# Kernel tuning notes

Hardware: AMD Instinct MI355X
Metric: run time of the kernel (lower is better)

## Reference

```python
"""Hybrid bidirectional encoder block: parallel gated branches (Griffin-style merge).

One layer (DEPTH=1):
  h  = RMSNorm(x)
  P  = h @ W_in   -> columns partitioned into [q | k | v | ssm-input | attn-gate | ssm-gate]
  A  = windowed GQA (|i-j| <= 128, learned per-head sink logit, partial rotary) on q,k,v
  S  = bidirectional S5 (32 groups x 16 channels, 64-dim complex diagonal state per group,
       ZOH, associative scan per direction, directions summed), Re(C h) + D u, GELU + GLU
  x  = x + W_out( sigmoid(g_attn) * (A @ W_attn_branch) + sigmoid(g_ssm) * (S @ W_ssm_branch) )
  x  = x + SwiGLU(RMSNorm(x))
  y  = RMSNorm_final(x)
Input x: (BATCH, SEQ, D_MODEL) float32. Output: (BATCH, SEQ, D_MODEL).
"""
import math
import jax, jax.numpy as jnp
from jax import lax

D_MODEL = 1024
BATCH = 8
SEQ = 4096
DEPTH = 1

N_HEADS = 8
N_KV_HEADS = 2
HEAD_DIM = 64
GQA_GROUP = N_HEADS // N_KV_HEADS
ATTN_WIDTH = N_HEADS * HEAD_DIM
KV_WIDTH = N_KV_HEADS * HEAD_DIM
ROPE_DIM = HEAD_DIM // 4
ROPE_THETA = 500000.0
WINDOW = 128
BLOCK = 128
SSM_GROUP_CH = 16
SSM_WIDTH = D_MODEL // 2
SSM_GROUPS = SSM_WIDTH // SSM_GROUP_CH
SSM_STATE = 64
D_FF = -(-8 * D_MODEL // (3 * 256)) * 256
IN_COLS = ATTN_WIDTH + 2 * KV_WIDTH + SSM_WIDTH + 2 * D_MODEL
SPLITS = [ATTN_WIDTH, ATTN_WIDTH + KV_WIDTH, ATTN_WIDTH + 2 * KV_WIDTH,
          ATTN_WIDTH + 2 * KV_WIDTH + SSM_WIDTH,
          ATTN_WIDTH + 2 * KV_WIDTH + SSM_WIDTH + D_MODEL]
RMS_EPS = 1e-6
NEG_INF = -1e30


def rmsnorm(x, g):
    xf = x.astype(jnp.float32)
    xf = xf * lax.rsqrt(jnp.mean(xf * xf, axis=-1, keepdims=True) + RMS_EPS)
    return (xf * g.astype(jnp.float32)).astype(x.dtype)


def rope_tables(seq_len):
    pos = jnp.arange(seq_len, dtype=jnp.float32)
    inv_freq = ROPE_THETA ** (-jnp.arange(0, ROPE_DIM, 2, dtype=jnp.float32) / ROPE_DIM)
    ang = pos[:, None] * inv_freq[None, :]
    return jnp.cos(ang)[:, None, :], jnp.sin(ang)[:, None, :]


def partial_rope(t, cos, sin):
    t = t.astype(jnp.float32)
    r, rest = t[..., :ROPE_DIM], t[..., ROPE_DIM:]
    r1, r2 = r[..., :ROPE_DIM // 2], r[..., ROPE_DIM // 2:]
    rot = jnp.concatenate([r1 * cos - r2 * sin, r2 * cos + r1 * sin], axis=-1)
    return jnp.concatenate([rot, rest], axis=-1)


def windowed_gqa(q, k, v, sink):
    """q: (B,L,H,dh), k,v: (B,L,Hkv,dh), sink: (H,). Bidirectional band |i-j|<=WINDOW."""
    b, L = q.shape[0], q.shape[1]
    nb = L // BLOCK
    qb = q.reshape(b, nb, BLOCK, N_KV_HEADS, GQA_GROUP, HEAD_DIM)
    pad = ((0, 0), (1, 1), (0, 0), (0, 0), (0, 0))
    kp = jnp.pad(k.reshape(b, nb, BLOCK, N_KV_HEADS, HEAD_DIM), pad)
    vp = jnp.pad(v.astype(jnp.float32).reshape(b, nb, BLOCK, N_KV_HEADS, HEAD_DIM), pad)
    kw = jnp.concatenate([kp[:, :-2], kp[:, 1:-1], kp[:, 2:]], axis=2)
    vw = jnp.concatenate([vp[:, :-2], vp[:, 1:-1], vp[:, 2:]], axis=2)
    scores = jnp.einsum('bnqkgd,bnskd->bnkgqs', qb, kw) * (HEAD_DIM ** -0.5)
    blk = jnp.arange(nb)[:, None, None]
    qpos = blk * BLOCK + jnp.arange(BLOCK)[None, :, None]
    kpos = (blk - 1) * BLOCK + jnp.arange(3 * BLOCK)[None, None, :]
    valid = (jnp.abs(qpos - kpos) <= WINDOW) & (kpos >= 0) & (kpos < L)
    scores = jnp.where(valid[None, :, None, None], scores, NEG_INF)
    s = sink.astype(jnp.float32).reshape(N_KV_HEADS, GQA_GROUP)[None, None, :, :, None, None]
    m = jnp.maximum(jnp.max(scores, axis=-1, keepdims=True), s)
    p = jnp.exp(scores - m)
    p = p / (jnp.sum(p, axis=-1, keepdims=True) + jnp.exp(s - m))
    out = jnp.einsum('bnkgqs,bnskd->bnqkgd', p, vw)
    return out.reshape(b, L, ATTN_WIDTH)


def s5_scan(u, lam_re, lam_im, log_dt, b_re, b_im):
    """One direction. u: (B,L,G,16) float32 -> complex state (B,L,G,P)."""
    L = u.shape[1]
    lam = lax.complex(lam_re.astype(jnp.float32), lam_im.astype(jnp.float32))
    dt = jnp.exp(log_dt.astype(jnp.float32))[:, None]
    lam_bar = jnp.exp(lam * dt)
    b_bar = ((lam_bar - 1.0) / lam)[..., None] * lax.complex(b_re.astype(jnp.float32),
                                                             b_im.astype(jnp.float32))
    bu = jnp.einsum('blgh,gph->blgp', u.astype(jnp.complex64), b_bar)
    a = jnp.broadcast_to(lam_bar, (1, L) + lam_bar.shape)

    def combine(c1, c2):
        a1, x1 = c1
        a2, x2 = c2
        return a1 * a2, a2 * x1 + x2

    _, h = lax.associative_scan(combine, (a, bu), axis=1)
    return h


def bidirectional_s5(u, lam_re, lam_im, log_dt, b_re, b_im, c_re, c_im, d, w_glu):
    """u: (B,L,SSM_WIDTH). Separate decay/step/input params per direction (index 0 fwd, 1 bwd)."""
    b, L = u.shape[0], u.shape[1]
    ug = u.astype(jnp.float32).reshape(b, L, SSM_GROUPS, SSM_GROUP_CH)
    h_f = s5_scan(ug, lam_re[0], lam_im[0], log_dt[0], b_re[0], b_im[0])
    h_b = s5_scan(ug[:, ::-1], lam_re[1], lam_im[1], log_dt[1], b_re[1], b_im[1])[:, ::-1]
    c = lax.complex(c_re.astype(jnp.float32), c_im.astype(jnp.float32))
    y = jnp.einsum('blgp,ghp->blgh', h_f + h_b, c).real + d.astype(jnp.float32) * ug
    y = jax.nn.gelu(y.reshape(b, L, SSM_WIDTH)).astype(u.dtype)
    return y * jax.nn.sigmoid(y @ w_glu)


def setup_inputs(seed: int = 0) -> dict:
    key = jax.random.key(seed)
    ks = jax.random.split(key, 24)
    nrm = lambda k, shape, scale: jax.random.normal(k, shape, jnp.float32) * scale
    Ls, G, P, H = DEPTH, SSM_GROUPS, SSM_STATE, SSM_GROUP_CH
    lam_im_init = jnp.pi * jnp.arange(P, dtype=jnp.float32)
    return {
        "x": jax.random.normal(ks[0], (BATCH, SEQ, D_MODEL), jnp.float32),
        "norm1_g": 1.0 + nrm(ks[1], (Ls, D_MODEL), 0.02),
        "w_in": nrm(ks[2], (Ls, D_MODEL, IN_COLS), D_MODEL ** -0.5),
        "attn_sink": nrm(ks[3], (Ls, N_HEADS), 0.5),
        "ssm_lambda_re": -0.5 + nrm(ks[4], (Ls, 2, G, P), 0.01),
        "ssm_lambda_im": lam_im_init + nrm(ks[5], (Ls, 2, G, P), 0.01),
        "ssm_log_dt": jax.random.uniform(ks[6], (Ls, 2, G), jnp.float32,
                                         math.log(1e-3), math.log(1e-1)),
        "ssm_b_re": nrm(ks[7], (Ls, 2, G, P, H), (2.0 * H) ** -0.5),
        "ssm_b_im": nrm(ks[8], (Ls, 2, G, P, H), (2.0 * H) ** -0.5),
        "ssm_c_re": nrm(ks[9], (Ls, G, H, P), (2.0 * P) ** -0.5),
        "ssm_c_im": nrm(ks[10], (Ls, G, H, P), (2.0 * P) ** -0.5),
        "ssm_d": nrm(ks[11], (Ls, G, H), 1.0),
        "w_glu": nrm(ks[12], (Ls, SSM_WIDTH, SSM_WIDTH), SSM_WIDTH ** -0.5),
        "w_attn_branch": nrm(ks[13], (Ls, ATTN_WIDTH, D_MODEL), ATTN_WIDTH ** -0.5),
        "w_ssm_branch": nrm(ks[14], (Ls, SSM_WIDTH, D_MODEL), SSM_WIDTH ** -0.5),
        "w_out": nrm(ks[15], (Ls, D_MODEL, D_MODEL), D_MODEL ** -0.5),
        "norm2_g": 1.0 + nrm(ks[16], (Ls, D_MODEL), 0.02),
        "w_ffn_gate": nrm(ks[17], (Ls, D_MODEL, D_FF), D_MODEL ** -0.5),
        "w_ffn_up": nrm(ks[18], (Ls, D_MODEL, D_FF), D_MODEL ** -0.5),
        "w_ffn_down": nrm(ks[19], (Ls, D_FF, D_MODEL), D_FF ** -0.5),
        "norm_f_g": 1.0 + nrm(ks[20], (D_MODEL,), 0.02),
    }


def reference(x, norm1_g, w_in, attn_sink, ssm_lambda_re, ssm_lambda_im, ssm_log_dt,
              ssm_b_re, ssm_b_im, ssm_c_re, ssm_c_im, ssm_d, w_glu, w_attn_branch,
              w_ssm_branch, w_out, norm2_g, w_ffn_gate, w_ffn_up, w_ffn_down, norm_f_g):
    b, L, _ = x.shape
    cos, sin = rope_tables(L)
    for layer in range(DEPTH):
        h = rmsnorm(x, norm1_g[layer])
        proj = h @ w_in[layer]
        q, k, v, u, g_attn, g_ssm = jnp.split(proj, SPLITS, axis=-1)
        q = partial_rope(q.reshape(b, L, N_HEADS, HEAD_DIM), cos, sin)
        k = partial_rope(k.reshape(b, L, N_KV_HEADS, HEAD_DIM), cos, sin)
        v = v.reshape(b, L, N_KV_HEADS, HEAD_DIM)
        attn = windowed_gqa(q, k, v, attn_sink[layer]).astype(x.dtype)
        ssm = bidirectional_s5(u, ssm_lambda_re[layer], ssm_lambda_im[layer], ssm_log_dt[layer],
                               ssm_b_re[layer], ssm_b_im[layer], ssm_c_re[layer],
                               ssm_c_im[layer], ssm_d[layer], w_glu[layer])
        merged = (jax.nn.sigmoid(g_attn) * (attn @ w_attn_branch[layer])
                  + jax.nn.sigmoid(g_ssm) * (ssm @ w_ssm_branch[layer]))
        x = x + merged @ w_out[layer]
        h2 = rmsnorm(x, norm2_g[layer])
        x = x + (jax.nn.silu(h2 @ w_ffn_gate[layer]) * (h2 @ w_ffn_up[layer])) @ w_ffn_down[layer]
    return rmsnorm(x, norm_f_g)
```

## Files before the change

kernel.hip:

```cpp
#include <hip/hip_runtime.h>
#include <hip/hip_cooperative_groups.h>
#include <cstdio>
#include <cstdint>
namespace cg = cooperative_groups;

#ifndef MK_RANGES
#define MK_RANGES {0, 11}
#endif
#ifndef MK_PER_PHASE
#define MK_PER_PHASE 0
#endif

#define LAS __attribute__((address_space(3)))
typedef unsigned short bf16_t;
typedef short bf16x8 __attribute__((ext_vector_type(8)));
typedef float f32x4 __attribute__((ext_vector_type(4)));
typedef float f32x2 __attribute__((ext_vector_type(2)));
typedef float f32x16 __attribute__((ext_vector_type(16)));
typedef unsigned u32x4 __attribute__((ext_vector_type(4)));
typedef unsigned u32x2 __attribute__((ext_vector_type(2)));
typedef __bf16 bf2_t __attribute__((ext_vector_type(2)));
#define DI __device__ __forceinline__

constexpr int NTOK = 32768, DM = 1024, SEQ = 4096, INC = 3328, DFF = 2816;
constexpr int CH = 32;
constexpr int NROW = NTOK / CH;
constexpr int UCK = 768;
constexpr float RMS_EPS = 1e-6f;

constexpr size_t MiB = 1u << 20;
constexpr size_t WS_WINT = 0;
constexpr size_t WS_SWIN = WS_WINT + (size_t)INC * DM * 2;
constexpr size_t WS_BT2 = WS_SWIN + (size_t)32 * 256 * 512 * 2;
constexpr size_t WS_WGLUT = WS_BT2 + (size_t)32 * 512 * 768 * 2;
constexpr size_t WS_BTCAT = WS_WGLUT + (size_t)512 * 512 * 2;
constexpr size_t WS_WOT = WS_BTCAT + (size_t)DM * DM * 2;
constexpr size_t WS_BTFFN = WS_WOT + (size_t)DM * DM * 2;
constexpr size_t WS_WDT = WS_BTFFN + (size_t)2 * DFF * DM * 2;
constexpr size_t WS_ROPE = WS_WDT + (size_t)DM * DFF * 2;
constexpr size_t WS_LAMT = WS_ROPE + (size_t)SEQ * 16 * 4;
constexpr size_t WS_SSQ1 = WS_LAMT + (size_t)32 * 2 * 64 * 2 * 4;
constexpr size_t WS_SSQ2 = WS_SSQ1 + (size_t)NTOK * 16 * 4;
constexpr size_t WS_BAR = WS_SSQ2 + (size_t)NTOK * 16 * 4;
constexpr size_t WS_WEND = WS_BAR + 4 * 3456 * 4 + 1024;
static_assert(WS_WEND <= 72 * MiB, "weights region");
constexpr size_t WS_H1 = 72 * MiB;
constexpr size_t WS_AS = WS_H1;
constexpr size_t WS_Q = 136 * MiB;
constexpr size_t WS_YG = WS_Q;
constexpr size_t WS_K = 168 * MiB;
constexpr size_t WS_V = 176 * MiB;
constexpr size_t WS_UCAT = 184 * MiB;
constexpr size_t WS_MG = WS_UCAT;
constexpr size_t WS_F = 232 * MiB;
constexpr size_t WS_GA = 264 * MiB;
constexpr size_t WS_GS = 328 * MiB;
constexpr size_t WS_XB = 392 * MiB;
constexpr size_t WS_HMID = 72 * MiB;
constexpr size_t WS_END = 456 * MiB;
static_assert(WS_HMID + (size_t)NTOK * DFF * 2 <= WS_GA, "hmid overlay");

constexpr int LDS_BYTES = 147456;

DI unsigned pk_bf16(float lo, float hi) { f32x2 v = {lo, hi}; bf2_t b = __builtin_convertvector(v, bf2_t); return __builtin_bit_cast(unsigned, b); }
DI float bf_lo(unsigned u) { return __uint_as_float(u << 16); }
DI float bf_hi(unsigned u) { return __uint_as_float(u & 0xffff0000u); }
DI u32x4 pack8(const f32x4& a, const f32x4& b) { u32x4 w; w.x = pk_bf16(a[0], a[1]); w.y = pk_bf16(a[2], a[3]); w.z = pk_bf16(b[0], b[1]); w.w = pk_bf16(b[2], b[3]); return w; }
DI void unpack8(const u32x4& w, f32x4& a, f32x4& b) { a[0] = bf_lo(w.x); a[1] = bf_hi(w.x); a[2] = bf_lo(w.y); a[3] = bf_hi(w.y); b[0] = bf_lo(w.z); b[1] = bf_hi(w.z); b[2] = bf_lo(w.w); b[3] = bf_hi(w.w); }
DI float sigmoid_f(float x) { return __builtin_amdgcn_rcpf(1.0f + __expf(-x)); }
DI float gelu_tanh(float x) { const float t = 1.5957691216f * (x + 0.044715f * x * x * x); return x * sigmoid_f(t); }
DI float wave_sum(float v) {
#pragma unroll
    for (int o = 1; o < 64; o <<= 1) v += __shfl_xor(v, o);
    return v;
}

namespace pg8 {
constexpr int BM = 256, BK = 64, HALF = 128, HTB = HALF * BK * 2, NXCD = 8, WGM = 8;
DI int lds_byte(int r, int c) { const int st = (r >> 4) * 2 + (c >> 5), rr = r & 15, cc = c & 31, ob = rr * 64 + cc * 2; return st * 1024 + (ob ^ (((ob >> 9) & 1) << 5)); }
DI void stage_rc(int b, int& R, int& C) { const int st = b / 1024, sb = b % 1024, swz = sb ^ (((sb >> 9) & 1) << 5); R = (st >> 1) * 16 + swz / 64; C = (st & 1) * 32 + (swz % 64) / 2; }
DI int perm32(int rho) { const int n = rho >> 4, i = rho & 15; return 8 * (i >> 2) + 4 * n + (i & 3); }

struct Unit { int pm, pn, kh; };
struct Gemm { const bf16_t* A; const bf16_t* Bt; int lda, ldb, K, ksubA; int kofsA, kofsB; };

DI int xcd_remap(int wgid, int nwg) { const int q = nwg / NXCD, r = nwg % NXCD, xcd = wgid % NXCD, off = wgid / NXCD; return (xcd < r ? xcd * (q + 1) : r * (q + 1) + (xcd - r) * q) + off; }
struct StaticOrder {
    int nM, nN, nwg, G, c, pair;
    DI void init(int nM_, int nN_, int G_, int c_, int pair_ = 0) { nM = nM_; nN = nN_; nwg = nM * nN; G = G_; c = c_; pair = pair_; }
    DI bool next(int i, Unit& u) const {
        const long L = (long)(pair ? (i >> 1) : i) * G + c; if (L >= nwg) return false;
        u.kh = pair ? (i & 1) : 0;
        const int wgid = xcd_remap((int)L, nwg);
        const int nig = WGM * nN, gid = wgid / nig, fm = gid * WGM, gsz = (nM - fm) < WGM ? (nM - fm) : WGM;
        u.pm = fm + ((wgid % nig) % gsz); u.pn = (wgid % nig) / gsz; return true;
    }
};
struct GroupOrder {
    int gm, gn, nwg, G, c;
    DI void init(int ngrp, int gm_, int gn_, int G_, int c_) { gm = gm_; gn = gn_; nwg = ngrp * gm * gn; G = G_; c = c_; }
    DI bool next(int i, Unit& u) const {
        const long L = (long)i * G + c; if (L >= nwg) return false;
        u.kh = 0;
        const int wgid = xcd_remap((int)L, nwg);
        const int per = gm * gn, g = wgid / per, r = wgid % per;
        u.pm = g * gm + (r % gm); u.pn = g * gn + (r / gm); return true;
    }
};

typedef f32x4 Acc[2][2][4][2];

template <class Epi, class Sched>
DI void gemm_phase(LAS unsigned char* lds, const Gemm g, const Sched& S, const Epi& E) {
    const int tid = threadIdx.x, wid = __builtin_amdgcn_readfirstlane(tid >> 6), lane = tid & 63, wr = wid >> 2, wc = wid & 3, fr = lane & 15, fq = lane >> 4;
    const int K = g.K, nt = K / BK;
    unsigned voffA[2], voffB[2];
#pragma unroll
    for (int i = 0; i < 2; ++i) { int R, C; stage_rc(tid * 16 + i * 8192, R, C); const int Rb = (R & ~31) + perm32(R & 31);
        voffA[i] = (unsigned)(R * g.lda + (C >> 4) * g.ksubA + (C & 15)) * 2u; voffB[i] = (unsigned)(Rb * g.ldb + C) * 2u; }
    const size_t kstepA = (size_t)g.ksubA * 8, kstepB = (size_t)(BK * 2);
    const size_t hstepA = (size_t)HALF * g.lda * 2, hstepB = (size_t)HALF * g.ldb * 2;
// ... 237 lines not shown
                for (int bj = 0; bj < 2; ++bj) w[ai][m][bj] = *(const u32x4*)(Gs + (size_t)(row0 + ai * 128 + m * 16) * DM + col0 + bj * 128);
        __builtin_amdgcn_sched_barrier(0);
#pragma unroll
        for (int ai = 0; ai < 2; ++ai)
#pragma unroll
            for (int m = 0; m < 4; ++m)
#pragma unroll
                for (int bj = 0; bj < 2; ++bj) {
                    const size_t o = (size_t)(row0 + ai * 128 + m * 16) * DM + col0 + bj * 128;
                    f32x4 s0, s1; unpack8(w[ai][m][bj], s0, s1);
                    f32x4 v0 = acc[ai][bj][m][0], v1 = acc[ai][bj][m][1];
#pragma unroll
                    for (int j = 0; j < 4; ++j) { v0[j] *= fmaxf(s0[j], 1e-30f); v1[j] *= fmaxf(s1[j], 1e-30f); }
                    *(u32x4*)(Mg + o) = pack8(v0, v1);
                }
    }
};
template <bool IN_BF> struct EpiRes {
    static constexpr int MID = 0;
    const float* xi; const bf16_t* xib; bf16_t* xb; float* ssq;
    DI void operator()(Acc& acc, const Unit& u, int wr, int wc, int fr, int fq) const {
        const int row0 = u.pm * 256 + wr * 64 + fr, col0 = u.pn * 256 + wc * 32 + 8 * fq;
#pragma unroll
        for (int ai = 0; ai < 2; ++ai) {
            f32x4 xv[4][2][2];
            if (IN_BF) {
                u32x4 w[4][2];
#pragma unroll
                for (int m = 0; m < 4; ++m)
#pragma unroll
                    for (int bj = 0; bj < 2; ++bj) w[m][bj] = *(const u32x4*)(xib + (size_t)(row0 + ai * 128 + m * 16) * DM + col0 + bj * 128);
                __builtin_amdgcn_sched_barrier(0);
#pragma unroll
                for (int m = 0; m < 4; ++m)
#pragma unroll
                    for (int bj = 0; bj < 2; ++bj) unpack8(w[m][bj], xv[m][bj][0], xv[m][bj][1]);
            } else {
#pragma unroll
                for (int m = 0; m < 4; ++m)
#pragma unroll
                    for (int bj = 0; bj < 2; ++bj) { const float* p = xi + (size_t)(row0 + ai * 128 + m * 16) * DM + col0 + bj * 128; xv[m][bj][0] = *(const f32x4*)p; xv[m][bj][1] = *(const f32x4*)(p + 4); }
                __builtin_amdgcn_sched_barrier(0);
            }
#pragma unroll
            for (int m = 0; m < 4; ++m) {
                const int row = row0 + ai * 128 + m * 16; float ss = 0.f;
#pragma unroll
                for (int bj = 0; bj < 2; ++bj) {
                    const size_t o = (size_t)row * DM + col0 + bj * 128;
                    const f32x4 v0 = xv[m][bj][0] + acc[ai][bj][m][0], v1 = xv[m][bj][1] + acc[ai][bj][m][1];
                    *(u32x4*)(xb + o) = pack8(v0, v1);
                    ss += (v0[0] * v0[0] + v0[1] * v0[1]) + (v0[2] * v0[2] + v0[3] * v0[3]) + (v1[0] * v1[0] + v1[1] * v1[1]) + (v1[2] * v1[2] + v1[3] * v1[3]);
                }
                ss += __shfl_xor(ss, 16); ss += __shfl_xor(ss, 32);
                if (fq == 0) ssq[(size_t)row * 16 + u.pn * 4 + wc] = ss;
            }
        }
    }
};
struct EpiFfn1 {
    static constexpr int MID = 0;
    const float* ssq; bf16_t* hmid;
    DI void operator()(Acc& acc, const Unit& u, int wr, int wc, int fr, int fq) const {
        const int row0 = u.pm * 256 + wr * 64 + fr, col0 = u.pn * 128 + wc * 32 + 8 * fq;
        f32x4 qv[2][4];
#pragma unroll
        for (int ai = 0; ai < 2; ++ai)
#pragma unroll
            for (int m = 0; m < 4; ++m) qv[ai][m] = *((const f32x4*)(ssq + (size_t)(row0 + ai * 128 + m * 16) * 16) + fq);
        __builtin_amdgcn_sched_barrier(0);
#pragma unroll
        for (int ai = 0; ai < 2; ++ai)
#pragma unroll
            for (int m = 0; m < 4; ++m) {
                const int row = row0 + ai * 128 + m * 16;
                float tot = (qv[ai][m][0] + qv[ai][m][1]) + (qv[ai][m][2] + qv[ai][m][3]);
                tot += __shfl_xor(tot, 16); tot += __shfl_xor(tot, 32);
                const float rs = 1.0f / sqrtf(tot * (1.0f / DM) + RMS_EPS);
                f32x4 v0, v1;
#pragma unroll
                for (int j = 0; j < 4; ++j) {
                    const float g0 = rs * acc[ai][0][m][0][j], g1 = rs * acc[ai][0][m][1][j];
                    v0[j] = g0 * sigmoid_f(g0) * (rs * acc[ai][1][m][0][j]); v1[j] = g1 * sigmoid_f(g1) * (rs * acc[ai][1][m][1][j]);
                }
                *(u32x4*)(hmid + (size_t)row * DFF + col0) = pack8(v0, v1);
            }
    }
};

DI void tr_item(const float* W, int K, int N, bf16_t* WT, int ldt, int koff, int mode, const float* scale, LAS float* scr, int item, int lane) {
    const int nblk = N / 32, kb = item / nblk, nb = item % nblk, k0 = 64 * kb, n0 = 32 * nb;
    float wv[32];
#pragma unroll
    for (int i = 0; i < 32; ++i) { const int kk = 2 * i + (lane >> 5); wv[i] = __builtin_nontemporal_load(W + (size_t)(k0 + kk) * N + n0 + (lane & 31)); }
    float sv = 1.0f; if (scale) sv = scale[k0 + lane];
#pragma unroll
    for (int i = 0; i < 32; ++i) { const int kk = 2 * i + (lane >> 5); const float w = wv[i] * __shfl(sv, kk); scr[kk * 33 + (lane & 31)] = w; }
    asm volatile("s_waitcnt lgkmcnt(0)" ::: "memory");
    const int c = lane & 7;
#pragma unroll
    for (int j = 0; j < 4; ++j) { const int n = (lane >> 3) + 8 * j; const LAS float* s = scr + (8 * c) * 33 + n;
        u32x4 o; o.x = pk_bf16(s[0 * 33], s[1 * 33]); o.y = pk_bf16(s[2 * 33], s[3 * 33]); o.z = pk_bf16(s[4 * 33], s[5 * 33]); o.w = pk_bf16(s[6 * 33], s[7 * 33]);
        const int ng = n0 + n; int rowd;
        if (mode == 0) rowd = ng; else if (mode == 3) { if (ng < 1280) rowd = ng; else { const int n2 = ng - 1280, cg2 = n2 & 1023; rowd = 1280 + (cg2 >> 7) * 256 + (n2 >= 1024 ? 128 : 0) + (cg2 & 127); } }
        else rowd = (ng >> 7) * 256 + (mode == 2 ? 128 : 0) + (ng & 127);
        *(u32x4*)(WT + (size_t)rowd * ldt + koff + k0 + 8 * c) = o; }
    asm volatile("s_waitcnt lgkmcnt(0)" ::: "memory");
}

DI void ssm_tables(LAS unsigned char* lds, int g, int hf, const float* lam_re, const float* lam_im, const float* log_dt, const float* b_re, const float* b_im,
                   const float* c_re, const float* c_im, const float* dvec, bf16_t* Win, bf16_t* Bt2, float* lamT) {
    LAS float* pw = (LAS float*)lds;
    LAS float* bb = pw + 8448;
    LAS float* cc = bb + 4096;
    LAS float* Kt = cc + 2048;
    LAS float* coef = Kt + 8192;
    const int tid = threadIdx.x;
    if (tid < 128) {
        const int dir = tid >> 6, p = tid & 63; const int gi = (dir * 32 + g) * 64 + p;
        const float lr = lam_re[gi], li = lam_im[gi], dt = expf(log_dt[dir * 32 + g]);
        const float mag = expf(lr * dt); float sn, cs; sincosf(li * dt, &sn, &cs);
        const float ar = mag * cs, ai = mag * sn;
        { const float nr = ar - 1.0f, ni = ai, den = lr * lr + li * li;
          coef[(dir * 64 + p) * 2] = (nr * lr + ni * li) / den; coef[(dir * 64 + p) * 2 + 1] = (ni * lr - nr * li) / den; }
        float wr_ = 1.f, wi_ = 0.f;
        for (int tau = 0; tau <= 32; ++tau) {
            pw[((dir * 64 + p) * 33 + tau) * 2] = wr_; pw[((dir * 64 + p) * 33 + tau) * 2 + 1] = wi_;
            if (tau == 32 && hf == 0) { lamT[((g * 2 + dir) * 64 + p) * 2] = wr_; lamT[((g * 2 + dir) * 64 + p) * 2 + 1] = wi_; }
            const float nr = wr_ * ar - wi_ * ai, ni = wr_ * ai + wi_ * ar; wr_ = nr; wi_ = ni;
        }
    }
    __syncthreads();
    for (int idx = tid; idx < 2048; idx += 512) {
        const int dir = idx >> 10, p = (idx >> 4) & 63, h = idx & 15; const int gi = ((dir * 32 + g) * 64 + p) * 16 + h;
        const float br = b_re[gi], bi = b_im[gi], cr = coef[(dir * 64 + p) * 2], ci = coef[(dir * 64 + p) * 2 + 1];
        bb[idx * 2] = cr * br - ci * bi; bb[idx * 2 + 1] = cr * bi + ci * br;
    }
    for (int idx = tid; idx < 1024; idx += 512) {
        const int hh = idx >> 6, p = idx & 63;
        cc[(p * 16 + hh) * 2] = c_re[g * 1024 + idx]; cc[(p * 16 + hh) * 2 + 1] = c_im[g * 1024 + idx];
    }
    __syncthreads();
    {
        const int dir = tid >> 8, tau = (tid >> 3) & 31, hl = tid & 7, hh = 8 * hf + hl;
        float a[16];
#pragma unroll
        for (int h = 0; h < 16; ++h) a[h] = 0.f;
        for (int p = 0; p < 64; p += 2) {
            f32x2 cv[2], pv[2]; f32x4 bv[2][8];
#pragma unroll
            for (int q = 0; q < 2; ++q) { cv[q] = *(const LAS f32x2*)(cc + ((p + q) * 16 + hh) * 2); pv[q] = *(const LAS f32x2*)(pw + ((dir * 64 + p + q) * 33 + tau) * 2);
                const LAS f32x4* bp = (const LAS f32x4*)(bb + (dir * 64 + p + q) * 32);
#pragma unroll
                for (int h2 = 0; h2 < 8; ++h2) bv[q][h2] = bp[h2]; }
            __builtin_amdgcn_sched_barrier(0);
#pragma unroll
            for (int q = 0; q < 2; ++q) {
                const float zr = cv[q][0] * pv[q][0] - cv[q][1] * pv[q][1], zi = cv[q][0] * pv[q][1] + cv[q][1] * pv[q][0];
#pragma unroll
                for (int h2 = 0; h2 < 8; ++h2) { a[2 * h2] += zr * bv[q][h2][0] - zi * bv[q][h2][1]; a[2 * h2 + 1] += zr * bv[q][h2][2] - zi * bv[q][h2][3]; }
            }
        }
#pragma unroll
        for (int h = 0; h < 16; ++h) Kt[((dir * 32 + tau) * 8 + hl) * 16 + h] = a[h];
    }
    __syncthreads();
    for (int idx = tid; idx < 8192; idx += 512) {
        const int s = idx & 31, rl = idx >> 5, t = rl >> 3, hl = rl & 7, hh = 8 * hf + hl, row = t * 16 + hh;
        float v[16];
        if (t > s) {
#pragma unroll
            for (int h = 0; h < 16; ++h) v[h] = Kt[(((t - s)) * 8 + hl) * 16 + h];
        } else if (t < s) {
#pragma unroll
            for (int h = 0; h < 16; ++h) v[h] = Kt[((32 + (s - t)) * 8 + hl) * 16 + h];
        } else {
            const float dd = dvec[g * 16 + hh];
#pragma unroll
            for (int h = 0; h < 16; ++h) v[h] = Kt[(hl) * 16 + h] + Kt[((32) * 8 + hl) * 16 + h] + (h == hh ? dd : 0.f);
        }
        u32x4 o0, o1;
        o0.x = pk_bf16(v[0], v[1]); o0.y = pk_bf16(v[2], v[3]); o0.z = pk_bf16(v[4], v[5]); o0.w = pk_bf16(v[6], v[7]);
        o1.x = pk_bf16(v[8], v[9]); o1.y = pk_bf16(v[10], v[11]); o1.z = pk_bf16(v[12], v[13]); o1.w = pk_bf16(v[14], v[15]);
        bf16_t* d = Bt2 + ((size_t)(g * 512 + row)) * UCK + s * 16;
        *(u32x4*)d = o0; *(u32x4*)(d + 8) = o1;
    }
    for (int idx = tid; idx < 256 * 32; idx += 512) {
        const int c8 = idx & 31, rl = idx >> 5, t = rl >> 3, hl = rl & 7, hh = 8 * hf + hl, row = t * 16 + hh;
        const int col = c8 * 8, dir = col >> 7, ri = (col >> 6) & 1, p0 = col & 63;
        const int e = dir ? (CH - t) : (t + 1);
        float v[8];
#pragma unroll
        for (int q = 0; q < 8; ++q) {
            const f32x2 cv = *(const LAS f32x2*)(cc + ((p0 + q) * 16 + hh) * 2), pv = *(const LAS f32x2*)(pw + ((dir * 64 + p0 + q) * 33 + e) * 2);
            v[q] = ri ? -(cv[0] * pv[1] + cv[1] * pv[0]) : (cv[0] * pv[0] - cv[1] * pv[1]);
        }
        u32x4 o; o.x = pk_bf16(v[0], v[1]); o.y = pk_bf16(v[2], v[3]); o.z = pk_bf16(v[4], v[5]); o.w = pk_bf16(v[6], v[7]);
        *(u32x4*)(Bt2 + ((size_t)(g * 512 + row)) * UCK + 512 + col) = o;
    }
    for (int idx = tid; idx < 4096; idx += 512) {
        const int s = idx & 31, cl = idx >> 5, dir = cl >> 6, ri = (cl >> 5) & 1, p = 32 * hf + (cl & 31), comp = dir * 128 + ri * 64 + p;
        const int e = dir ? s : (CH - 1 - s);
        const float pr = pw[((dir * 64 + p) * 33 + e) * 2], pi = pw[((dir * 64 + p) * 33 + e) * 2 + 1];
        const LAS float* bp = bb + (dir * 64 + p) * 32;
        float v[16];
#pragma unroll
        for (int h = 0; h < 16; ++h) { const float br = bp[2 * h], bi = bp[2 * h + 1]; v[h] = ri ? (pr * bi + pi * br) : (pr * br - pi * bi); }
        u32x4 o0, o1;
        o0.x = pk_bf16(v[0], v[1]); o0.y = pk_bf16(v[2], v[3]); o0.z = pk_bf16(v[4], v[5]); o0.w = pk_bf16(v[6], v[7]);
        o1.x = pk_bf16(v[8], v[9]); o1.y = pk_bf16(v[10], v[11]); o1.z = pk_bf16(v[12], v[13]); o1.w = pk_bf16(v[14], v[15]);
        bf16_t* d = Win + ((size_t)(g * 256 + comp)) * 512 + s * 16;
        *(u32x4*)d = o0; *(u32x4*)(d + 8) = o1;
    }
    __syncthreads();
// ... 13 lines not shown
    if (u0 < u1) ATT_PREFETCH(u0);
    for (int unit = u0; unit < u1; ++unit) {
        const int kvh = unit & 1, qb = (unit >> 1) & 63, b = unit >> 7;
        const int q0 = qb * 64, key0 = q0 - 128;
        __syncthreads();
#pragma unroll
        for (int it = 0; it < 5; ++it) {
            const int idx = tid + 512 * it, key = idx >> 3, piece = idx & 7;
            const u32x4 kv = kreg[it], vv = vreg[it];
            *(LAS u32x4*)(Kl + key * KS + piece * 8) = kv;
            LAS bf16_t* vp = Vl + (piece * 8) * VS + key;
            vp[0 * VS] = (bf16_t)(vv.x & 0xffffu); vp[1 * VS] = (bf16_t)(vv.x >> 16); vp[2 * VS] = (bf16_t)(vv.y & 0xffffu); vp[3 * VS] = (bf16_t)(vv.y >> 16);
            vp[4 * VS] = (bf16_t)(vv.z & 0xffffu); vp[5 * VS] = (bf16_t)(vv.z >> 16); vp[6 * VS] = (bf16_t)(vv.w & 0xffffu); vp[7 * VS] = (bf16_t)(vv.w >> 16);
        }
        __syncthreads();
        bf16x8 qf[4];
#pragma unroll
        for (int ds = 0; ds < 4; ++ds) qf[ds] = qreg[ds];
        if (unit + 1 < u1) ATT_PREFETCH(unit + 1);
        const int hq = kvh * 4 + (wid >> 1), qh = wid & 1;
        const int qmin = q0 + qh * 32, qmax = qmin + 31;
        const int qpos = qmin + r32; const size_t qrow = (size_t)(b * SEQ + qpos);
        float mrun = sink[hq] * 1.44269504f, lrun = 1.0f;
        f32x16 o0, o1;
#pragma unroll
        for (int r = 0; r < 16; ++r) { o0[r] = 0.f; o1[r] = 0.f; }
        for (int kt = 0; kt < 5; ++kt) {
            f32x16 s0, s1;
            const int ks0 = key0 + kt * 64, ks1 = ks0 + 32;
            const int st0 = (ks0 + 31 < qmin - 128 || ks0 > qmax + 128 || ks0 + 31 < 0 || ks0 >= SEQ) ? 0 : ((ks0 >= qmax - 128 && ks0 + 31 <= qmin + 128 && ks0 >= 0 && ks0 + 31 < SEQ) ? 1 : 2);
            const int st1 = (ks1 + 31 < qmin - 128 || ks1 > qmax + 128 || ks1 + 31 < 0 || ks1 >= SEQ) ? 0 : ((ks1 >= qmax - 128 && ks1 + 31 <= qmin + 128 && ks1 >= 0 && ks1 + 31 < SEQ) ? 1 : 2);
            float mx = mrun;
            bf16x8 kfa[4], kfb[4]; u32x2 vlo[4][2], vhi[4][2];
#pragma unroll
            for (int ds = 0; ds < 4; ++ds) { kfa[ds] = *(const LAS bf16x8*)(Kl + (kt * 64 + r32) * KS + ds * 16 + hi * 8); kfb[ds] = *(const LAS bf16x8*)(Kl + (kt * 64 + 32 + r32) * KS + ds * 16 + hi * 8); }
#pragma unroll
            for (int j = 0; j < 4; ++j) { const int kk = kt * 64 + (j >> 1) * 32 + (j & 1) * 16 + 4 * hi;
                vlo[j][0] = *(const LAS u32x2*)(Vl + (r32) * VS + kk); vhi[j][0] = *(const LAS u32x2*)(Vl + (r32) * VS + kk + 8);
                vlo[j][1] = *(const LAS u32x2*)(Vl + (32 + r32) * VS + kk); vhi[j][1] = *(const LAS u32x2*)(Vl + (32 + r32) * VS + kk + 8); }
            __builtin_amdgcn_sched_barrier(0);
#define ATT_SUB(sv, stv, kfx) \
            if (stv == 0) { _Pragma("unroll") for (int r = 0; r < 16; ++r) sv[r] = -1e30f; } \
            else { \
                _Pragma("unroll") for (int r = 0; r < 16; ++r) sv[r] = 0.f; \
                _Pragma("unroll") for (int ds = 0; ds < 4; ++ds) sv = MFMA32(kfx[ds], qf[ds], sv); \
                if (stv == 2) { const int kb_ = key0 + kt * 64 + ((&kfx[0] == &kfb[0]) ? 32 : 0) + 4 * hi; \
                    _Pragma("unroll") for (int r = 0; r < 16; ++r) { const int kp = kb_ + (r & 3) + 8 * (r >> 2); const int d = qpos - kp; \
                        const bool ok = (d <= 128) && (d >= -128) && (kp >= 0) && (kp < SEQ); sv[r] = ok ? sv[r] : -1e30f; } } \
                _Pragma("unroll") for (int r = 0; r < 16; ++r) mx = fmaxf(mx, sv[r]); \
            }
            ATT_SUB(s0, st0, kfa)
            ATT_SUB(s1, st1, kfb)
#undef ATT_SUB
            mx = fmaxf(mx, __shfl_xor(mx, 32));
            const float alpha = __builtin_amdgcn_exp2f(mrun - mx); mrun = mx;
            float sum = 0.f;
#pragma unroll
            for (int r = 0; r < 16; ++r) { s0[r] = __builtin_amdgcn_exp2f(s0[r] - mx); s1[r] = __builtin_amdgcn_exp2f(s1[r] - mx); sum += s0[r] + s1[r]; }
            sum += __shfl_xor(sum, 32);
            lrun = lrun * alpha + sum;
            if (__builtin_amdgcn_ballot_w64(alpha != 1.0f) != 0ull) {
#pragma unroll
                for (int r = 0; r < 16; ++r) { o0[r] *= alpha; o1[r] *= alpha; }
            }
#pragma unroll
            for (int j = 0; j < 4; ++j) {
                if ((j < 2 ? st0 : st1) == 0) continue;
                u32x4 pw4;
                if (j < 2) { pw4.x = pk_bf16(s0[8 * (j & 1) + 0], s0[8 * (j & 1) + 1]); pw4.y = pk_bf16(s0[8 * (j & 1) + 2], s0[8 * (j & 1) + 3]); pw4.z = pk_bf16(s0[8 * (j & 1) + 4], s0[8 * (j & 1) + 5]); pw4.w = pk_bf16(s0[8 * (j & 1) + 6], s0[8 * (j & 1) + 7]); }
                else       { pw4.x = pk_bf16(s1[8 * (j & 1) + 0], s1[8 * (j & 1) + 1]); pw4.y = pk_bf16(s1[8 * (j & 1) + 2], s1[8 * (j & 1) + 3]); pw4.z = pk_bf16(s1[8 * (j & 1) + 4], s1[8 * (j & 1) + 5]); pw4.w = pk_bf16(s1[8 * (j & 1) + 6], s1[8 * (j & 1) + 7]); }
                const bf16x8 pf = __builtin_bit_cast(bf16x8, pw4);
                { const u32x4 vw = {vlo[j][0].x, vlo[j][0].y, vhi[j][0].x, vhi[j][0].y}; o0 = MFMA32(__builtin_bit_cast(bf16x8, vw), pf, o0); }
                { const u32x4 vw = {vlo[j][1].x, vlo[j][1].y, vhi[j][1].x, vhi[j][1].y}; o1 = MFMA32(__builtin_bit_cast(bf16x8, vw), pf, o1); }
            }
        }
        const float inv = 1.0f / lrun;
        bf16_t* op = AS + qrow * DM + hq * 64 + 4 * hi;
#pragma unroll
        for (int g4 = 0; g4 < 4; ++g4) {
            u32x2 w0, w1;
            w0.x = pk_bf16(o0[4 * g4] * inv, o0[4 * g4 + 1] * inv); w0.y = pk_bf16(o0[4 * g4 + 2] * inv, o0[4 * g4 + 3] * inv);
            w1.x = pk_bf16(o1[4 * g4] * inv, o1[4 * g4 + 1] * inv); w1.y = pk_bf16(o1[4 * g4 + 2] * inv, o1[4 * g4 + 3] * inv);
            *(u32x2*)(op + 8 * g4) = w0; *(u32x2*)(op + 32 + 8 * g4) = w1;
        }
    }
    __syncthreads();
}

DI void scan_blk(LAS unsigned char* lds, const float* F, const float* lamT, bf16_t* ucat, int blk) {
    LAS float* E = (LAS float*)lds;
    const int tid = threadIdx.x, seg = tid >> 7, cl = tid & 127;
    {
        const int chain = blk * 128 + cl, p = chain & 63, dir = (chain >> 6) & 1, b = (chain >> 7) & 7, g = chain >> 10;
        const float ar = lamT[((g * 2 + dir) * 64 + p) * 2], ai = lamT[((g * 2 + dir) * 64 + p) * 2 + 1];
        const int comp = dir * 128 + p, rowbase = g * NROW + b * 128;
        float pr[32], pi[32]; float sr = 0.f, si = 0.f;
#pragma unroll
        for (int jj = 0; jj < 32; ++jj) {
            const int j = seg * 32 + jj, ci = dir ? 127 - j : j;
            const float fr = F[(size_t)(rowbase + ci) * 256 + comp], fi = F[(size_t)(rowbase + ci) * 256 + comp + 64];
            pr[jj] = sr; pi[jj] = si;
            const float nr = ar * sr - ai * si + fr, ni = ar * si + ai * sr + fi; sr = nr; si = ni;
        }
        __syncthreads();
        E[(seg * 128 + cl) * 2] = sr; E[(seg * 128 + cl) * 2 + 1] = si;
        __syncthreads();
        float a32r = ar, a32i = ai;
#pragma unroll
        for (int q = 0; q < 5; ++q) { const float nr = a32r * a32r - a32i * a32i, ni = 2.f * a32r * a32i; a32r = nr; a32i = ni; }
        float cr = 0.f, ci_ = 0.f;
#pragma unroll
        for (int s = 0; s < 3; ++s) if (s < seg) { const float er = E[(s * 128 + cl) * 2], ei = E[(s * 128 + cl) * 2 + 1]; const float nr = a32r * cr - a32i * ci_ + er, ni = a32r * ci_ + a32i * cr + ei; cr = nr; ci_ = ni; }
// ... 82 lines not shown
    const int gw = bx * 8 + wid, NGW = G * 8;
    unsigned char* ws = args.ws;
    const float* x = args.in[0];
    bf16_t* WinT = (bf16_t*)(ws + WS_WINT); bf16_t* SWin = (bf16_t*)(ws + WS_SWIN); bf16_t* Bt2 = (bf16_t*)(ws + WS_BT2); bf16_t* WgluT = (bf16_t*)(ws + WS_WGLUT);
    bf16_t* BtCat = (bf16_t*)(ws + WS_BTCAT); bf16_t* WoT = (bf16_t*)(ws + WS_WOT); bf16_t* BtFfn = (bf16_t*)(ws + WS_BTFFN); bf16_t* WdT = (bf16_t*)(ws + WS_WDT);
    float* rope = (float*)(ws + WS_ROPE); float* lamT = (float*)(ws + WS_LAMT); float* ssq1 = (float*)(ws + WS_SSQ1); float* ssq2 = (float*)(ws + WS_SSQ2);
    bf16_t* H1 = (bf16_t*)(ws + WS_H1); bf16_t* AS = (bf16_t*)(ws + WS_AS); bf16_t* Qb = (bf16_t*)(ws + WS_Q); bf16_t* yg = (bf16_t*)(ws + WS_YG);
    bf16_t* Kb = (bf16_t*)(ws + WS_K); bf16_t* Vb = (bf16_t*)(ws + WS_V); bf16_t* ucat = (bf16_t*)(ws + WS_UCAT); bf16_t* Mg = (bf16_t*)(ws + WS_MG);
    float* Fst = (float*)(ws + WS_F); bf16_t* Ga = (bf16_t*)(ws + WS_GA); bf16_t* Gs = (bf16_t*)(ws + WS_GS); bf16_t* Xb = (bf16_t*)(ws + WS_XB); bf16_t* Hmid = (bf16_t*)(ws + WS_HMID);
    float* out = args.out; bf16_t* X2b = (bf16_t*)(ws + WS_GA);
    const int lo = args.ph_lo, hi = args.ph_hi;
    if (lo < 0) cg::this_grid().sync();
    volatile LAS unsigned* xst = (volatile LAS unsigned*)(lds + 131072);
    if (tid == 0) { xst[0] = 0u; xst[1] = 0u; xst[2] = 0u; xst[3] = 0u; }
    __syncthreads();
    const XcdBarrier xbar = xcd_barrier_post((unsigned*)(ws + WS_BAR) + args.li * XCD_BAR_WORDS, xst);
#ifndef PHASE_MASK
#define PHASE_MASK 0x7ff
#endif
#define IN(k) (((PHASE_MASK >> (k)) & 1) && lo <= (k) && (k) < hi)
#if MK_PER_PHASE
#define SEAM(k) do { } while (0)
#else
#define SEAM(k) do { if (IN(k) && IN((k) + 1)) xcd_barrier(xbar); } while (0)
#endif

#define DEFERRED_TRANSPOSES(it0, it1) do { if (bx >= 128) { LAS float* scr = (LAS float*)(lds + wid * 8448); \
        constexpr int I_GLU = 8 * 16, I_AB = 8 * 32, I_SB = 8 * 32, I_O = 16 * 32, I_G = 16 * 88, I_U = 16 * 88; \
        for (int it = (it0) + (bx - 128) * 8 + wid; it < (it1); it += (G - 128) * 8) { int r = it; \
            if (r < I_GLU) { tr_item(args.in[12], 512, 512, WgluT, 512, 0, 0, nullptr, scr, r, lane); continue; } r -= I_GLU; \
            if (r < I_AB) { tr_item(args.in[13], 512, DM, BtCat, DM, 0, 0, nullptr, scr, r, lane); continue; } r -= I_AB; \
            if (r < I_SB) { tr_item(args.in[14], 512, DM, BtCat, DM, 512, 0, nullptr, scr, r, lane); continue; } r -= I_SB; \
            if (r < I_O) { tr_item(args.in[15], DM, DM, WoT, DM, 0, 0, nullptr, scr, r, lane); continue; } r -= I_O; \
            if (r < I_G) { tr_item(args.in[17], DM, DFF, BtFfn, DM, 0, 1, args.in[16], scr, r, lane); continue; } r -= I_G; \
            if (r < I_U) { tr_item(args.in[18], DM, DFF, BtFfn, DM, 0, 2, args.in[16], scr, r, lane); continue; } r -= I_U; \
            tr_item(args.in[19], DFF, DM, WdT, DFF, 0, 0, nullptr, scr, r, lane); } \
        __syncthreads(); } } while (0)
    constexpr int N_DEFERRED = 8 * 16 + 8 * 32 + 8 * 32 + 16 * 32 + 16 * 88 + 16 * 88 + 44 * 32, N_DEF_P1 = N_DEFERRED;

    if (IN(0)) {
        if (bx < 64) ssm_tables(lds, bx >> 1, bx & 1, args.in[4], args.in[5], args.in[6], args.in[7], args.in[8], args.in[9], args.in[10], args.in[11], SWin, Bt2, lamT);
        else if (bx < 128) {
            const int i = (bx - 64) * 512 + tid;
            const int pos = i >> 3, j = i & 7; const float inv = powf(500000.0f, -(float)j / 8.0f); float sn, cs; sincosf((float)pos * inv, &sn, &cs);
            rope[pos * 16 + j] = cs; rope[pos * 16 + 8 + j] = sn;
        }
        {
            LAS float* scr = (LAS float*)(lds + wid * 8448);
            constexpr int NTR = 16 * 104, NITEMS = NTR + NTOK / 4;
            const float* g1 = args.in[1];
            f32x4 g1v[4];
#pragma unroll
            for (int j = 0; j < 4; ++j) g1v[j] = *((const f32x4*)g1 + lane + 64 * j);
            const int nslot = (G - 64) * 16 + 512;
            const int s0_ = bx >= 64 ? ((bx - 64) * 8 + wid) * 2 : (G - 64) * 16 + bx * 8 + wid, ns_ = bx >= 64 ? 2 : 1;
            for (int itb = 0; itb < NITEMS; itb += nslot)
            for (int sub = 0; sub < ns_; ++sub) {
                const int it = itb + s0_ + sub; if (it >= NITEMS) break;
                int r = it;
                if (r >= NTR) {
                    const int m0 = (r - NTR) * 4;
                    f32x4 v[4][4]; float ssv[4];
#pragma unroll
                    for (int q = 0; q < 4; ++q) { const f32x4* xr = (const f32x4*)(x + (size_t)(m0 + q) * DM) + lane;
#pragma unroll
                        for (int j = 0; j < 4; ++j) v[q][j] = __builtin_nontemporal_load(xr + 64 * j); }
#pragma unroll
                    for (int q = 0; q < 4; ++q) { float s_ = 0.f;
#pragma unroll
                        for (int j = 0; j < 4; ++j) s_ += (v[q][j][0] * v[q][j][0] + v[q][j][1] * v[q][j][1]) + (v[q][j][2] * v[q][j][2] + v[q][j][3] * v[q][j][3]);
                        ssv[q] = 1.0f / sqrtf(wave_sum(s_) * (1.0f / DM) + RMS_EPS); }
#pragma unroll
                    for (int j = 0; j < 4; ++j) { const f32x4 gv = g1v[j];
#pragma unroll
                        for (int q = 0; q < 4; ++q) { const f32x4 w = v[q][j] * ssv[q] * gv; u32x2 o; o.x = pk_bf16(w[0], w[1]); o.y = pk_bf16(w[2], w[3]); *((u32x2*)(H1 + (size_t)(m0 + q) * DM) + lane + 64 * j) = o; } }
                    continue;
                }
                tr_item(args.in[2], DM, INC, WinT, DM, 0, 3, nullptr, scr, r, lane);
            }
        }
        __syncthreads();
    }
    SEAM(0);
    if (IN(1)) {
        pg8::Gemm g{H1, WinT, DM, DM, DM, 16, 0, 0}; pg8::StaticOrder S; S.init(NTOK / 256, INC / 256, G, bx);
        EpiIn E{Qb, Kb, Vb, ucat, Ga, Gs, rope};
        pg8::gemm_phase(lds, g, S, E);
        DEFERRED_TRANSPOSES(0, N_DEF_P1);
    }
    SEAM(1);
    if (IN(2)) {
        {
            pg8::Gemm g{ucat, SWin, UCK, 512, 512, 16, 0, 0}; pg8::GroupOrder S; S.init(32, 4, 1, G, bx); EpiF E{Fst}; pg8::gemm_phase(lds, g, S, E);
            for (int i = 0; ; ++i) { Unit u; if (!S.next(i, u)) break;
                asm volatile("s_waitcnt vmcnt(0)" ::: "memory"); __syncthreads();
                scan_blk(lds, Fst, lamT, ucat, u.pm * 2); scan_blk(lds, Fst, lamT, ucat, u.pm * 2 + 1); }
        }
        DEFERRED_TRANSPOSES(N_DEF_P1, N_DEFERRED);
        {
            int u0, u1;
            if (G == 256) { if (bx < 128) { u0 = bx * 3; u1 = u0 + 3; } else { u0 = 384 + (bx - 128) * 5; u1 = u0 + 5; } }
            else { const int per = (1024 + G - 1) / G; u0 = bx * per; u1 = u0 + per < 1024 ? u0 + per : 1024; if (u0 > 1024) u0 = 1024; }
            attn_phase(lds, Qb, Kb, Vb, AS, args.in[3], u0, u1);
        }
    }
    SEAM(2);
    if (IN(4)) { pg8::Gemm g{ucat, Bt2, UCK, UCK, UCK, 16, 0, 0}; pg8::GroupOrder S; S.init(32, 4, 2, G, bx); EpiY E{yg}; pg8::gemm_phase(lds, g, S, E); }
    SEAM(4);
// ... 66 lines not shown
```

Baseline: 1.112 ms.

## Use permlane32 swap for cross-half reductions, simplify SSM table loop, rebalance phase-0 slots

Replaces the xor-32 shuffles in the RMS-norm epilogues and the attention softmax max/sum with permlane32_swap, a cheaper cross-half exchange that avoids LDS-backed bpermute. It also rewrites the SSM kernel-table loop to process one state index per iteration instead of batching two with a scheduling barrier, which lowers register pressure. Finally it changes the phase-0 work distribution so SSM-table blocks give only four waves to the transpose/norm items, leaving the other waves idle. These are several unrelated micro-changes, each touching a different part of the kernel.

```diff
diff --git a/kernel.hip b/kernel.hip
--- a/kernel.hip
+++ b/kernel.hip
@@ -67,6 +67,8 @@
 DI float bf_hi(unsigned u) { return __uint_as_float(u & 0xffff0000u); }
 DI u32x4 pack8(const f32x4& a, const f32x4& b) { u32x4 w; w.x = pk_bf16(a[0], a[1]); w.y = pk_bf16(a[2], a[3]); w.z = pk_bf16(b[0], b[1]); w.w = pk_bf16(b[2], b[3]); return w; }
 DI void unpack8(const u32x4& w, f32x4& a, f32x4& b) { a[0] = bf_lo(w.x); a[1] = bf_hi(w.x); a[2] = bf_lo(w.y); a[3] = bf_hi(w.y); b[0] = bf_lo(w.z); b[1] = bf_hi(w.z); b[2] = bf_lo(w.w); b[3] = bf_hi(w.w); }
+DI float xhalf_sum(float x) { const unsigned u = __float_as_uint(x); const auto r = __builtin_amdgcn_permlane32_swap(u, u, false, false); return __uint_as_float(r[0]) + __uint_as_float(r[1]); }
+DI float xhalf_max(float x) { const unsigned u = __float_as_uint(x); const auto r = __builtin_amdgcn_permlane32_swap(u, u, false, false); return fmaxf(__uint_as_float(r[0]), __uint_as_float(r[1])); }
 DI float sigmoid_f(float x) { return __builtin_amdgcn_rcpf(1.0f + __expf(-x)); }
 DI float gelu_tanh(float x) { const float t = 1.5957691216f * (x + 0.044715f * x * x * x); return x * sigmoid_f(t); }
 DI float wave_sum(float v) {
@@ -410,7 +412,7 @@
                     *(u32x4*)(xb + o) = pack8(v0, v1);
                     ss += (v0[0] * v0[0] + v0[1] * v0[1]) + (v0[2] * v0[2] + v0[3] * v0[3]) + (v1[0] * v1[0] + v1[1] * v1[1]) + (v1[2] * v1[2] + v1[3] * v1[3]);
                 }
-                ss += __shfl_xor(ss, 16); ss += __shfl_xor(ss, 32);
+                ss += __shfl_xor(ss, 16); ss = xhalf_sum(ss);
                 if (fq == 0) ssq[(size_t)row * 16 + u.pn * 4 + wc] = ss;
             }
         }
@@ -433,7 +435,7 @@
             for (int m = 0; m < 4; ++m) {
                 const int row = row0 + ai * 128 + m * 16;
                 float tot = (qv[ai][m][0] + qv[ai][m][1]) + (qv[ai][m][2] + qv[ai][m][3]);
-                tot += __shfl_xor(tot, 16); tot += __shfl_xor(tot, 32);
+                tot += __shfl_xor(tot, 16); tot = xhalf_sum(tot);
                 const float rs = 1.0f / sqrtf(tot * (1.0f / DM) + RMS_EPS);
                 f32x4 v0, v1;
 #pragma unroll
@@ -504,20 +506,12 @@
         float a[16];
 #pragma unroll
         for (int h = 0; h < 16; ++h) a[h] = 0.f;
-        for (int p = 0; p < 64; p += 2) {
-            f32x2 cv[2], pv[2]; f32x4 bv[2][8];
-#pragma unroll
-            for (int q = 0; q < 2; ++q) { cv[q] = *(const LAS f32x2*)(cc + ((p + q) * 16 + hh) * 2); pv[q] = *(const LAS f32x2*)(pw + ((dir * 64 + p + q) * 33 + tau) * 2);
-                const LAS f32x4* bp = (const LAS f32x4*)(bb + (dir * 64 + p + q) * 32);
-#pragma unroll
-                for (int h2 = 0; h2 < 8; ++h2) bv[q][h2] = bp[h2]; }
-            __builtin_amdgcn_sched_barrier(0);
-#pragma unroll
-            for (int q = 0; q < 2; ++q) {
-                const float zr = cv[q][0] * pv[q][0] - cv[q][1] * pv[q][1], zi = cv[q][0] * pv[q][1] + cv[q][1] * pv[q][0];
-#pragma unroll
-                for (int h2 = 0; h2 < 8; ++h2) { a[2 * h2] += zr * bv[q][h2][0] - zi * bv[q][h2][1]; a[2 * h2 + 1] += zr * bv[q][h2][2] - zi * bv[q][h2][3]; }
-            }
+        for (int p = 0; p < 64; ++p) {
+            const f32x2 cv = *(const LAS f32x2*)(cc + (p * 16 + hh) * 2), pv = *(const LAS f32x2*)(pw + ((dir * 64 + p) * 33 + tau) * 2);
+            const float zr = cv[0] * pv[0] - cv[1] * pv[1], zi = cv[0] * pv[1] + cv[1] * pv[0];
+            const LAS f32x4* bp = (const LAS f32x4*)(bb + (dir * 64 + p) * 32);
+#pragma unroll
+            for (int h2 = 0; h2 < 8; ++h2) { const f32x4 bv = bp[h2]; a[2 * h2] += zr * bv[0] - zi * bv[1]; a[2 * h2 + 1] += zr * bv[2] - zi * bv[3]; }
         }
 #pragma unroll
         for (int h = 0; h < 16; ++h) Kt[((dir * 32 + tau) * 8 + hl) * 16 + h] = a[h];
@@ -637,12 +631,12 @@
             ATT_SUB(s0, st0, kfa)
             ATT_SUB(s1, st1, kfb)
 #undef ATT_SUB
-            mx = fmaxf(mx, __shfl_xor(mx, 32));
+            mx = xhalf_max(mx);
             const float alpha = __builtin_amdgcn_exp2f(mrun - mx); mrun = mx;
             float sum = 0.f;
 #pragma unroll
             for (int r = 0; r < 16; ++r) { s0[r] = __builtin_amdgcn_exp2f(s0[r] - mx); s1[r] = __builtin_amdgcn_exp2f(s1[r] - mx); sum += s0[r] + s1[r]; }
-            sum += __shfl_xor(sum, 32);
+            sum = xhalf_sum(sum);
             lrun = lrun * alpha + sum;
             if (__builtin_amdgcn_ballot_w64(alpha != 1.0f) != 0ull) {
 #pragma unroll
@@ -831,8 +825,8 @@
             f32x4 g1v[4];
 #pragma unroll
             for (int j = 0; j < 4; ++j) g1v[j] = *((const f32x4*)g1 + lane + 64 * j);
-            const int nslot = (G - 64) * 16 + 512;
-            const int s0_ = bx >= 64 ? ((bx - 64) * 8 + wid) * 2 : (G - 64) * 16 + bx * 8 + wid, ns_ = bx >= 64 ? 2 : 1;
+            const int nslot = (G - 64) * 16 + 256;
+            const int s0_ = bx >= 64 ? ((bx - 64) * 8 + wid) * 2 : (G - 64) * 16 + bx * 4 + (wid & 3), ns_ = bx >= 64 ? 2 : (wid < 4 ? 1 : 0);
             for (int itb = 0; itb < NITEMS; itb += nslot)
             for (int sub = 0; sub < ns_; ++sub) {
                 const int it = itb + s0_ + sub; if (it >= NITEMS) break;
```

Result: no change. 1.109 ms (median of 2 runs) (-0.2%).
